# Kernel tuning notes

Hardware: AMD Instinct MI355X
Metric: run time of the kernel (lower is better)

## Reference

```python
import jax, jax.numpy as jnp
from jax import lax
import numpy as np

D_MODEL = 1024
BATCH = 8
SEQ = 2048
DEPTH = 1

MEM_LEN = 256
HEAD_DIM = 64
NSA_HEADS = 16
NSA_KV_GROUPS = 4
NSA_HPG = NSA_HEADS // NSA_KV_GROUPS
CMP_LEN = 32
CMP_STRIDE = 16
CMP_HIDDEN = 256
SEL_BLOCK = 64
SEL_TOPK = 8
WINDOW = 512
Q_BLOCK = 128
ROPE_THETA = 500000.0
ROPE_DIM = HEAD_DIM // 4
RNN_WIDTH = D_MODEL
RNN_BLOCKS = 16
RNN_BLOCK_DIM = RNN_WIDTH // RNN_BLOCKS
CONV_WIDTH = 4
RGLRU_C = 8.0
XATTN_HEADS = 4
XATTN_WIDTH = XATTN_HEADS * HEAD_DIM
D_FF = 4 * D_MODEL
N_BRANCHES = 3
RMS_EPS = 1e-6

NSA_Q = NSA_HEADS * HEAD_DIM
NSA_KV = NSA_KV_GROUPS * HEAD_DIM
NSA_GATES = NSA_HEADS * 3
IN_WIDTHS = (NSA_Q, NSA_KV, NSA_KV, NSA_KV, NSA_KV, NSA_KV, NSA_KV, NSA_GATES,
             RNN_WIDTH, RNN_WIDTH, XATTN_WIDTH, N_BRANCHES * D_MODEL)
D_IN = sum(IN_WIDTHS)


def rms_norm(x, g):
    xf = x.astype(jnp.float32)
    y = xf * lax.rsqrt(jnp.mean(xf * xf, axis=-1, keepdims=True) + RMS_EPS)
    return (y * g.astype(jnp.float32)).astype(x.dtype)


def masked_softmax(s, mask):
    s = jnp.where(mask, s.astype(jnp.float32), -jnp.inf)
    m = jnp.max(s, axis=-1, keepdims=True)
    m = jnp.where(jnp.isfinite(m), m, 0.0)
    e = jnp.exp(s - m)
    return e / jnp.maximum(jnp.sum(e, axis=-1, keepdims=True), 1e-30)


def rope_tables(pos):
    inv = 1.0 / (ROPE_THETA ** (jnp.arange(0, ROPE_DIM, 2, dtype=jnp.float32) / ROPE_DIM))
    ang = pos.astype(jnp.float32)[:, None] * inv[None, :]
    return jnp.cos(ang), jnp.sin(ang)


def apply_partial_rope(x, cos, sin):
    half = ROPE_DIM // 2
    xf = x.astype(jnp.float32)
    x1 = xf[..., :half]
    x2 = xf[..., half:ROPE_DIM]
    out = jnp.concatenate([x1 * cos - x2 * sin, x2 * cos + x1 * sin, xf[..., ROPE_DIM:]], axis=-1)
    return out.astype(x.dtype)


def cmp_to_sel_weights(n_cmp, n_sel):
    c0 = np.arange(n_cmp)[:, None] * CMP_STRIDE
    s0 = np.arange(n_sel)[None, :] * SEL_BLOCK
    ov = np.clip(np.minimum(c0 + CMP_LEN, s0 + SEL_BLOCK) - np.maximum(c0, s0), 0, None)
    return (ov / CMP_LEN).astype(np.float32)


def compress_blocks(kv, pos_emb, w1, w2):
    B, G, S, hd = kv.shape
    n_cmp = (S - CMP_LEN) // CMP_STRIDE + 1
    idx = jnp.arange(n_cmp)[:, None] * CMP_STRIDE + jnp.arange(CMP_LEN)[None, :]
    blocks = kv[:, :, idx, :] + pos_emb
    flat = blocks.reshape(B, G, n_cmp, CMP_LEN * hd)
    return jax.nn.gelu(flat @ w1) @ w2


def nsa_mixer(q, k_c, v_c, k_s, v_s, k_w, v_w, gates):
    B, G, Hg, S, hd = q.shape
    n_cmp = k_c.shape[2]
    n_sel = S // SEL_BLOCK
    n_top = min(SEL_TOPK, n_sel)
    nq = S // Q_BLOCK
    scale = HEAD_DIM ** -0.5
    c2s = jnp.asarray(cmp_to_sel_weights(n_cmp, n_sel))
    cmp_end = jnp.arange(n_cmp) * CMP_STRIDE + (CMP_LEN - 1)
    ks_blocks = k_s.reshape(B, G, n_sel, SEL_BLOCK, hd)
    vs_blocks = v_s.reshape(B, G, n_sel, SEL_BLOCK, hd)
    kw_pad = jnp.pad(k_w, ((0, 0), (0, 0), (WINDOW, 0), (0, 0)))
    vw_pad = jnp.pad(v_w, ((0, 0), (0, 0), (WINDOW, 0), (0, 0)))
    bi = jnp.arange(B)[:, None, None, None]
    gi = jnp.arange(G)[None, :, None, None]
    blk_ids = jnp.arange(n_sel)

    def block(args):
        i, q_b, g_b = args
        t = i * Q_BLOCK + jnp.arange(Q_BLOCK)
        s_c = jnp.einsum('bghqd,bgnd->bghqn', q_b, k_c) * scale
        p_c = masked_softmax(s_c, cmp_end[None, :] <= t[:, None])
        o_c = jnp.einsum('bghqn,bgnd->bghqd', p_c.astype(q_b.dtype), v_c)
        imp = jnp.einsum('bghqn,ns->bgqs', p_c, c2s)
        cur = (t // SEL_BLOCK)[:, None]
        forced = (blk_ids == 0) | (blk_ids == cur) | (blk_ids == cur - 1)
        future = blk_ids * SEL_BLOCK > t[:, None]
        imp = jnp.where(forced, jnp.inf, jnp.where(future, -jnp.inf, imp))
        _, idx = lax.top_k(imp, n_top)
        k_g = ks_blocks[bi, gi, idx]
        v_g = vs_blocks[bi, gi, idx]
        key_pos = (idx[..., None] * SEL_BLOCK + jnp.arange(SEL_BLOCK)).reshape(B, G, 1, Q_BLOCK, n_top * SEL_BLOCK)
        s_s = jnp.einsum('bghqd,bgqkld->bghqkl', q_b, k_g).reshape(B, G, Hg, Q_BLOCK, n_top * SEL_BLOCK) * scale
        p_s = masked_softmax(s_s, key_pos <= t[:, None])
        o_s = jnp.einsum('bghqkl,bgqkld->bghqd',
                         p_s.astype(q_b.dtype).reshape(B, G, Hg, Q_BLOCK, n_top, SEL_BLOCK), v_g)
        start = i * Q_BLOCK
        k_b = lax.dynamic_slice_in_dim(kw_pad, start, Q_BLOCK + WINDOW, axis=2)
        v_b = lax.dynamic_slice_in_dim(vw_pad, start, Q_BLOCK + WINDOW, axis=2)
        w_pos = start - WINDOW + jnp.arange(Q_BLOCK + WINDOW)
        mask_w = (w_pos[None, :] <= t[:, None]) & (w_pos[None, :] > t[:, None] - WINDOW)
        s_w = jnp.einsum('bghqd,bgkd->bghqk', q_b, k_b) * scale
        p_w = masked_softmax(s_w, mask_w)
        o_w = jnp.einsum('bghqk,bgkd->bghqd', p_w.astype(q_b.dtype), v_b)
        return g_b[..., 0:1] * o_c + g_b[..., 1:2] * o_s + g_b[..., 2:3] * o_w

    q_blocks = jnp.moveaxis(q.reshape(B, G, Hg, nq, Q_BLOCK, hd), 3, 0)
    g_blocks = jnp.moveaxis(gates.reshape(B, G, Hg, nq, Q_BLOCK, 3), 3, 0)
    out = lax.map(block, (jnp.arange(nq), q_blocks, g_blocks))
    out = jnp.moveaxis(out, 0, 3).reshape(B, G, Hg, S, hd)
    return out.transpose(0, 3, 1, 2, 4).reshape(B, S, G * Hg * hd)


def causal_depthwise_conv(x, w, b):
    S = x.shape[1]
    xp = jnp.pad(x, ((0, 0), (CONV_WIDTH - 1, 0), (0, 0)))
    y = b
    for k in range(CONV_WIDTH):
        y = y + xp[:, k:k + S, :] * w[k]
    return y


def rg_lru(xr, w_a, b_a, w_i, b_i, lam):
    B, S, C = xr.shape
    xb = xr.reshape(B, S, RNN_BLOCKS, RNN_BLOCK_DIM)
    r = jax.nn.sigmoid(jnp.einsum('bsnk,nkj->bsnj', xb, w_a).reshape(B, S, C) + b_a)
    gi = jax.nn.sigmoid(jnp.einsum('bsnk,nkj->bsnj', xb, w_i).reshape(B, S, C) + b_i)
    log_a = -RGLRU_C * r.astype(jnp.float32) * jax.nn.softplus(-lam.astype(jnp.float32))
    a = jnp.exp(log_a)
    mult = jnp.sqrt(-jnp.expm1(2.0 * log_a))
    u = mult * (gi * xr).astype(jnp.float32)

    def combine(c1, c2):
        a1, b1 = c1
        a2, b2 = c2
        return a1 * a2, a2 * b1 + b2

    _, h = lax.associative_scan(combine, (a, u), axis=1)
    return h.astype(xr.dtype)


def cross_attention(q_x, mem, g_mem, w_mem_kv, w_xo):
    B, S, _ = q_x.shape
    M = mem.shape[1]
    q = q_x.reshape(B, S, XATTN_HEADS, HEAD_DIM)
    kv = (rms_norm(mem, g_mem) @ w_mem_kv).reshape(B, M, 2, XATTN_HEADS, HEAD_DIM)
    s = jnp.einsum('bshd,bmhd->bhsm', q, kv[:, :, 0]) * (HEAD_DIM ** -0.5)
    p = jax.nn.softmax(s.astype(jnp.float32), axis=-1).astype(q.dtype)
    o = jnp.einsum('bhsm,bmhd->bshd', p, kv[:, :, 1]).reshape(B, S, XATTN_WIDTH)
    return o @ w_xo


def setup_inputs(seed: int = 0) -> dict:
    key = jax.random.key(seed)
    ks = jax.random.split(key, 32)
    L = DEPTH

    def nrm(k, shape, fan_in):
        return jax.random.normal(k, shape, jnp.float32) * (fan_in ** -0.5)

    def gain(k, shape):
        return 1.0 + 0.02 * jax.random.normal(k, shape, jnp.float32)

    def small(k, shape):
        return 0.02 * jax.random.normal(k, shape, jnp.float32)

    u = jax.random.uniform(ks[20], (L, RNN_WIDTH), jnp.float32, 0.9, 0.999) ** (1.0 / RGLRU_C)
    rg_lambda = jnp.log(u) - jnp.log1p(-u)
    return {
        "x": jax.random.normal(ks[0], (BATCH, SEQ, D_MODEL), jnp.float32),
        "mem": jax.random.normal(ks[1], (BATCH, MEM_LEN, D_MODEL), jnp.float32),
        "g_mix": gain(ks[2], (L, D_MODEL)),
        "w_in": nrm(ks[3], (L, D_MODEL, D_IN), D_MODEL),
        "cmp_pos_k": small(ks[4], (L, CMP_LEN, HEAD_DIM)),
        "cmp_pos_v": small(ks[5], (L, CMP_LEN, HEAD_DIM)),
        "w_cmp_k1": nrm(ks[6], (L, CMP_LEN * HEAD_DIM, CMP_HIDDEN), CMP_LEN * HEAD_DIM),
        "w_cmp_k2": nrm(ks[7], (L, CMP_HIDDEN, HEAD_DIM), CMP_HIDDEN),
        "w_cmp_v1": nrm(ks[8], (L, CMP_LEN * HEAD_DIM, CMP_HIDDEN), CMP_LEN * HEAD_DIM),
        "w_cmp_v2": nrm(ks[9], (L, CMP_HIDDEN, HEAD_DIM), CMP_HIDDEN),
        "conv_w": nrm(ks[10], (L, CONV_WIDTH, RNN_WIDTH), CONV_WIDTH),
        "conv_b": small(ks[11], (L, RNN_WIDTH)),
        "w_rg_a": nrm(ks[12], (L, RNN_BLOCKS, RNN_BLOCK_DIM, RNN_BLOCK_DIM), RNN_BLOCK_DIM),
        "b_rg_a": small(ks[13], (L, RNN_WIDTH)),
        "w_rg_i": nrm(ks[14], (L, RNN_BLOCKS, RNN_BLOCK_DIM, RNN_BLOCK_DIM), RNN_BLOCK_DIM),
        "b_rg_i": small(ks[15], (L, RNN_WIDTH)),
        "rg_lambda": rg_lambda,
        "g_mem": gain(ks[16], (L, D_MODEL)),
        "w_mem_kv": nrm(ks[17], (L, D_MODEL, 2 * XATTN_WIDTH), D_MODEL),
        "w_xo": nrm(ks[18], (L, XATTN_WIDTH, D_MODEL), XATTN_WIDTH),
        "w_o": nrm(ks[19], (L, D_MODEL, D_MODEL), D_MODEL),
        "g_mlp": gain(ks[21], (L, D_MODEL)),
        "w_up": nrm(ks[22], (L, D_MODEL, D_FF), D_MODEL),
        "w_down": nrm(ks[23], (L, D_FF, D_MODEL), D_FF),
        "g_final": gain(ks[24], (D_MODEL,)),
    }


def reference(x, mem, g_mix, w_in, cmp_pos_k, cmp_pos_v, w_cmp_k1, w_cmp_k2, w_cmp_v1, w_cmp_v2,
              conv_w, conv_b, w_rg_a, b_rg_a, w_rg_i, b_rg_i, rg_lambda, g_mem, w_mem_kv, w_xo,
              w_o, g_mlp, w_up, w_down, g_final):
    B, S, D = x.shape
    G, Hg, hd = NSA_KV_GROUPS, NSA_HPG, HEAD_DIM
    offsets = np.cumsum(IN_WIDTHS)[:-1].tolist()
    cos, sin = rope_tables(jnp.arange(S))
    n_cmp = (S - CMP_LEN) // CMP_STRIDE + 1
    cos_c, sin_c = rope_tables(jnp.arange(n_cmp) * CMP_STRIDE + (CMP_LEN - 1))

    def to_groups(t):
        return t.reshape(B, S, G, hd).transpose(0, 2, 1, 3)

    h = x
    for l in range(DEPTH):
        u = rms_norm(h, g_mix[l])
        z = u @ w_in[l]
        (q_n, kc_raw, vc_raw, k_s, v_s, k_w, v_w, nsa_g,
         x_rnn, g_rnn, q_x, merge_g) = jnp.split(z, offsets, axis=-1)

        q = q_n.reshape(B, S, G, Hg, hd).transpose(0, 2, 3, 1, 4)
        q = apply_partial_rope(q, cos, sin)
        k_s = apply_partial_rope(to_groups(k_s), cos, sin)
        k_w = apply_partial_rope(to_groups(k_w), cos, sin)
        k_c = compress_blocks(to_groups(kc_raw), cmp_pos_k[l], w_cmp_k1[l], w_cmp_k2[l])
        k_c = apply_partial_rope(k_c, cos_c, sin_c)
        v_c = compress_blocks(to_groups(vc_raw), cmp_pos_v[l], w_cmp_v1[l], w_cmp_v2[l])
# ... rest of the reference not shown
```

## Files before the change

kernel.hip:

```cpp
#include <hip/hip_runtime.h>
#include <hip/hip_cooperative_groups.h>
#include <cstdint>
#include <cstdio>
namespace cg = cooperative_groups;

#ifndef MULTI
#define MULTI 0
#endif

typedef unsigned short bf16_t;
typedef short bf16x8 __attribute__((ext_vector_type(8)));
typedef float f32x4 __attribute__((ext_vector_type(4)));
typedef __bf16 bfv2 __attribute__((ext_vector_type(2)));
typedef float f32x2 __attribute__((ext_vector_type(2)));
typedef unsigned u32x4 __attribute__((ext_vector_type(4)));
typedef unsigned u32x2 __attribute__((ext_vector_type(2)));
#define DEV __device__ __forceinline__
DEV int opaque_tid() { int t = threadIdx.x; asm volatile("" : "+v"(t)); return t; }
#define MFMA16(a, b, c) __builtin_amdgcn_mfma_f32_16x16x32_bf16((a), (b), (c), 0, 0, 0)

constexpr int T = 16384, S = 2048;
constexpr int ZW = 4480;
constexpr int C_Q = 0, C_KC = 1024, C_VC = 1280, C_KS = 1536, C_KW = 1792, C_XR = 2048, C_GR = 3072, C_QX = 4096, C_G = 4352;
constexpr int NCMP = 127;
// ... 38 lines not shown
DEV float lo_f(unsigned u) { return __uint_as_float(u << 16); }
DEV float hi_f(unsigned u) { return __uint_as_float(u & 0xffff0000u); }
DEV float sigm(float x) { return __builtin_amdgcn_rcpf(1.f + __expf(-x)); }
DEV float gelu_t(float x) {
    float y = 0.7978845608028654f * (x + 0.044715f * x * x * x);
    float e = __expf(2.f * y);
    float th = 1.f - 2.f * __builtin_amdgcn_rcpf(1.f + e);
    return 0.5f * x * (1.f + th);
}
DEV float wave_sum(float v) {
#pragma unroll
    for (int o = 32; o >= 1; o >>= 1) v += __shfl_xor(v, o);
    return v;
}

DEV int map_col(int mapid, int r) {
    if (mapid == 0) return r;
    if (mapid == 1) {
        if (r < 1536) return r;
        if (r < 1792) return 1536 + (r - 1536);
        if (r < 2048) return 2048 + (r - 1792);
        if (r < 3072) return 2608 + (r - 2048);
        if (r < 4096) return 3632 + (r - 3072);
        if (r < 4352) return 4656 + (r - 4096);
        if (r < 4400) return 2560 + (r - 4352);
        if (r < 4480) return -1;
        if (r < 4736) return 1792 + (r - 4480);
        return 2304 + (r - 4736);
    }
    int pn = r / 96, rem = r - pn * 96, wc = rem / 48, rem2 = rem - wc * 48, gidx = rem2 >> 4, cc = rem2 & 15;
    return 4912 + gidx * 1024 + pn * 32 + wc * 16 + cc;
}

DEV void transpose_tile(const float* __restrict__ src, int ld, bf16_t* __restrict__ dst, int K, int r0, int k0, int mapid, char* smem) {
    float* sm = (float*)smem;
    const int tid = threadIdx.x, lane = tid & 63, w = tid >> 6;
    __syncthreads();
    const int sc = map_col(mapid, r0 + lane);
#pragma unroll
    for (int i = 0; i < 16; ++i) {
        int kk = w + 4 * i;
        float v = sc >= 0 ? src[(size_t)(k0 + kk) * ld + sc] : 0.f;
        sm[kk * 65 + lane] = v;
    }
    __syncthreads();
    const int rr = tid >> 2, kq = (tid & 3) * 16;
    unsigned o[8];
#pragma unroll
    for (int e = 0; e < 8; ++e) o[e] = pk2(sm[(kq + 2 * e) * 65 + rr], sm[(kq + 2 * e + 1) * 65 + rr]);
    uint4* dp = (uint4*)(dst + (size_t)(r0 + rr) * K + k0 + kq);
    dp[0] = make_uint4(o[0], o[1], o[2], o[3]);
    dp[1] = make_uint4(o[4], o[5], o[6], o[7]);
}

template <bool OUTF32>
DEV void rownorm(const float* __restrict__ src, const float* __restrict__ g, bf16_t* dstb, float* dstf, int row) {
    const int lane = threadIdx.x & 63;
    const float4* sp = (const float4*)(src + (size_t)row * 1024);
    float4 v[4];
    float ss = 0.f;
#pragma unroll
    for (int i = 0; i < 4; ++i) { v[i] = sp[lane + 64 * i]; ss += v[i].x * v[i].x + v[i].y * v[i].y + v[i].z * v[i].z + v[i].w * v[i].w; }
    ss = wave_sum(ss);
    const float r = rsqrtf(ss * (1.0f / 1024.0f) + 1e-6f);
#pragma unroll
    for (int i = 0; i < 4; ++i) {
        float4 gg = ((const float4*)g)[lane + 64 * i];
        float a = v[i].x * r * gg.x, b = v[i].y * r * gg.y, c = v[i].z * r * gg.z, d = v[i].w * r * gg.w;
        if (OUTF32) ((float4*)(dstf + (size_t)row * 1024))[lane + 64 * i] = make_float4(a, b, c, d);
        else ((uint2*)(dstb + (size_t)row * 1024))[lane + 64 * i] = make_uint2(pk2(a, b), pk2(c, d));
    }
}

DEV void rope_job(float* ct, float* st, int job) {
    const int e = job * 256 + threadIdx.x;
    const int pos = e >> 3, i = e & 7;
    const double inv = exp(-(double)i * 0.125 * 13.122363377404328);
    const double ang = (double)pos * inv;
    const double kq = rint(ang * 0.6366197723675814);
    const double r = ang - kq * 1.5707963267948966;
    const double r2 = r * r;
    const double sn = r * (1.0 + r2 * (-1.0 / 6 + r2 * (1.0 / 120 + r2 * (-1.0 / 5040 + r2 * (1.0 / 362880 + r2 * (-1.0 / 39916800 + r2 * (1.0 / 6227020800.0)))))));
    const double cs = 1.0 + r2 * (-0.5 + r2 * (1.0 / 24 + r2 * (-1.0 / 720 + r2 * (1.0 / 40320 + r2 * (-1.0 / 3628800 + r2 * (1.0 / 479001600.0))))));
    const int q = ((int)kq) & 3;
    double s_, c_;
    if (q == 0) { s_ = sn; c_ = cs; } else if (q == 1) { s_ = cs; c_ = -sn; } else if (q == 2) { s_ = -sn; c_ = -cs; } else { s_ = -cs; c_ = sn; }
    ct[e] = (float)c_; st[e] = (float)s_;
}

struct ALPlain {
    const bf16_t* A; int lda;
    const char* base; unsigned off0;
    DEV void init(int row0, int lrow, int lk) { base = (const char*)(A + (size_t)row0 * lda); off0 = (unsigned)(lrow * lda + lk) * 2u; }
    DEV u32x4 load(int i, int k0) const { return *(const u32x4*)(base + (off0 + (unsigned)(i * 64 * lda) + (unsigned)(k0 * 2))); }
    DEV u32x4 fix(int, const u32x4& v, int) const { return v; }
};
struct ALCmp {
    const bf16_t* ZA; const float* spos; int colbase;
    unsigned roff[4]; int lk_;
    DEV void init(int row0, int lrow, int lk) {
        lk_ = lk;
#pragma unroll
        for (int i = 0; i < 4; ++i) {
            const int row = row0 + lrow + 32 * i;
            const int bg = row / NCMP, n = row - bg * NCMP, b = bg >> 2, g = bg & 3;
            roff[i] = row < NCROWS ? (unsigned)(((b * S + 16 * n) * ZW + colbase + g * 64 + lk) * 2) : 0xffffffffu;
        }
    }
    DEV u32x4 load(int i, int k0) const {
        if (roff[i] == 0xffffffffu) return (u32x4){0u, 0u, 0u, 0u};
        return *(const u32x4*)((const char*)ZA + (roff[i] + (unsigned)((k0 >> 6) * ZW * 2)));
    }
    DEV u32x4 fix(int i, const u32x4& v, int k0) const {
        if (roff[i] == 0xffffffffu) return v;
        const float4 p0 = *(const float4*)(spos + k0 + lk_), p1 = *(const float4*)(spos + k0 + lk_ + 4);
        u32x4 o;
        o.x = pk2(lo_f(v.x) + p0.x, hi_f(v.x) + p0.y); o.y = pk2(lo_f(v.y) + p0.z, hi_f(v.y) + p0.w);
        o.z = pk2(lo_f(v.z) + p1.x, hi_f(v.z) + p1.y); o.w = pk2(lo_f(v.w) + p1.z, hi_f(v.w) + p1.w);
        return o;
    }
};

template <int TM, int TN, bool SWAP, class AL, class EP>
DEV void gemm_tile(AL al, const bf16_t* __restrict__ Bt, int ldb, int K, int pm, int pn, const EP& ep, char* smem) {
    constexpr int BM = TM * 32, BN = TN * 32, NA = TM, NBB = TN;
    bf16_t* sA = (bf16_t*)smem;
    bf16_t* sB = sA + BM * 72;
    const int tid = opaque_tid(), wid = tid >> 6, lane = tid & 63, wr = wid >> 1, wc = wid & 1, fr = lane & 15, fq = lane >> 4;
    f32x4 acc[TM][TN];
#pragma unroll
    for (int m = 0; m < TM; ++m)
#pragma unroll
        for (int n = 0; n < TN; ++n) acc[m][n] = (f32x4){0.f, 0.f, 0.f, 0.f};
    const int lrow = tid >> 3, lk = (tid & 7) * 8;
    u32x4 ra[NA], rb[NBB];
    al.init(pm * BM, lrow, lk);
    const char* bbase = (const char*)(Bt + (size_t)(pn * BN) * ldb);
    const unsigned boff = (unsigned)(lrow * ldb + lk) * 2u;
#pragma unroll
    for (int i = 0; i < NA; ++i) ra[i] = al.load(i, 0);
#pragma unroll
    for (int i = 0; i < NBB; ++i) rb[i] = *(const u32x4*)(bbase + (boff + (unsigned)(i * 64 * ldb)));
    int nk = K >> 6;
    asm volatile("" : "+s"(nk));
    bf16_t* sWa = sA + lrow * 72 + lk;
    bf16_t* sWb = sB + lrow * 72 + lk;
    const bf16_t* sAr = sA + (wr * TM * 16 + fr) * 72 + fq * 8;
    const bf16_t* sBr = sB + (wc * TN * 16 + fr) * 72 + fq * 8;
#pragma unroll 1
    for (int kt = 0; kt < nk; ++kt) {
        __syncthreads();
#pragma unroll
        for (int i = 0; i < NA; ++i) *(u32x4*)(sWa + (32 * i) * 72) = al.fix(i, ra[i], kt * 64);
#pragma unroll
        for (int i = 0; i < NBB; ++i) *(u32x4*)(sWb + (32 * i) * 72) = rb[i];
        __syncthreads();
        if (kt + 1 < nk) {
            const int k0 = (kt + 1) * 64;
#pragma unroll
            for (int i = 0; i < NA; ++i) ra[i] = al.load(i, k0);
#pragma unroll
            for (int i = 0; i < NBB; ++i) rb[i] = *(const u32x4*)(bbase + (boff + (unsigned)(i * 64 * ldb) + (unsigned)(k0 * 2)));
        }
        __builtin_amdgcn_sched_barrier(0);
        __builtin_amdgcn_s_setprio(1);
#pragma unroll
        for (int ks = 0; ks < 2; ++ks) {
            bf16x8 bfr[TN];
#pragma unroll
            for (int n = 0; n < TN; ++n) bfr[n] = *(const bf16x8*)(sBr + (n * 16) * 72 + ks * 32);
#pragma unroll
            for (int m = 0; m < TM; ++m) {
                const bf16x8 af = *(const bf16x8*)(sAr + (m * 16) * 72 + ks * 32);
#pragma unroll
                for (int n = 0; n < TN; ++n) acc[m][n] = SWAP ? MFMA16(bfr[n], af, acc[m][n]) : MFMA16(af, bfr[n], acc[m][n]);
            }
        }
        __builtin_amdgcn_s_setprio(0);
    }
    ep.run(acc, pm * BM + wr * TM * 16, pn * BN + wc * TN * 16, fr, fq);
}

DEV uint2 pk4(const f32x4& a) { return make_uint2(pk2(a[0], a[1]), pk2(a[2], a[3])); }

template <bool SWAP>
struct EpiZA {
    bf16_t *ZA, *VST, *VWT; const float *ropec, *ropes;
    DEV void run(f32x4 (&acc)[8][4], int R0, int C0, int fr, int fq) const {
#pragma unroll
        for (int n = 0; n < 4; ++n) {
            const int col0 = C0 + n * 16;
#pragma unroll
            for (int m = 0; m < 8; ++m) {
                f32x4 a = acc[m][n];
                if (!SWAP) {
// ... 45 lines not shown
                }
            }
    }
};
struct EpiHid {
    bf16_t* H;
    DEV void run(f32x4 (&acc)[4][4], int R0, int C0, int fr, int fq) const {
#pragma unroll
        for (int n = 0; n < 4; ++n)
#pragma unroll
            for (int m = 0; m < 4; ++m) {
                const int c = C0 + n * 16 + 4 * fq, r = R0 + m * 16 + fr;
                f32x4 a = acc[m][n];
#pragma unroll
                for (int j = 0; j < 4; ++j) a[j] = gelu_t(a[j]);
                if (r < NCROWS) *(uint2*)(H + (size_t)r * 256 + c) = pk4(a);
            }
    }
};
template <int ACT>
struct EpiBf {
    bf16_t* O; int ldo;
    DEV void run(f32x4 (&acc)[8][4], int R0, int C0, int fr, int fq) const {
#pragma unroll
        for (int n = 0; n < 4; ++n)
#pragma unroll
            for (int m = 0; m < 8; ++m) {
                const int c = C0 + n * 16 + 4 * fq, r = R0 + m * 16 + fr;
                f32x4 a = acc[m][n];
                if (ACT == 1) {
#pragma unroll
                    for (int j = 0; j < 4; ++j) { const float v = fmaxf(a[j], 0.f); a[j] = v * v; }
                }
                *(uint2*)(O + (size_t)r * ldo + c) = pk4(a);
            }
    }
};
struct EpiRes {
    const float* R; float* O;
    DEV void run(f32x4 (&acc)[8][4], int R0, int C0, int fr, int fq) const {
#pragma unroll
        for (int n = 0; n < 4; ++n)
#pragma unroll
            for (int m = 0; m < 8; ++m) {
                const size_t o = (size_t)(R0 + m * 16 + fr) * 1024 + C0 + n * 16 + 4 * fq;
                const f32x4 r = *(const f32x4*)(R + o);
                *(f32x4*)(O + o) = r + acc[m][n];
            }
    }
};
struct EpiMerge {
    const bf16_t *ZA, *YX; bf16_t* Y;
    DEV void run(f32x4 (&acc)[8][3], int R0, int C0, int fr, int fq) const {
        const int ch = (C0 / 48) * 16 + 4 * fq;
#pragma unroll
        for (int m = 0; m < 8; ++m) {
            const size_t row = (size_t)(R0 + m * 16 + fr);
            const uint2 a = *(const uint2*)(ZA + row * ZW + C_Q + ch), b = *(const uint2*)(ZA + row * ZW + C_GR + ch), c = *(const uint2*)(YX + row * 1024 + ch);
            f32x4 y;
            y[0] = sigm(acc[m][0][0]) * lo_f(a.x) + sigm(acc[m][1][0]) * lo_f(b.x) + sigm(acc[m][2][0]) * lo_f(c.x);
            y[1] = sigm(acc[m][0][1]) * hi_f(a.x) + sigm(acc[m][1][1]) * hi_f(b.x) + sigm(acc[m][2][1]) * hi_f(c.x);
            y[2] = sigm(acc[m][0][2]) * lo_f(a.y) + sigm(acc[m][1][2]) * lo_f(b.y) + sigm(acc[m][2][2]) * lo_f(c.y);
            y[3] = sigm(acc[m][0][3]) * hi_f(a.y) + sigm(acc[m][1][3]) * hi_f(b.y) + sigm(acc[m][2][3]) * hi_f(c.y);
            *(uint2*)(Y + row * 1024 + ch) = pk4(y);
        }
    }
};

DEV bool tile_map(int idx, int NT, int& pm, int& pn) {
    const int x = idx & 7, pl = (idx >> 3) & 7, pmid = (idx >> 6) & 7, st = idx >> 9;
    pm = pmid * 8 + x;
    pn = st * 8 + pl;
    return pn < NT;
}
DEV int tile_count(int NT) { return ((NT + 7) / 8) * 512; }

DEV void cmp2_job(const Params& P, int job) {
    char* aux = (char*)P.out;
    const int lane = threadIdx.x & 63, w = threadIdx.x >> 6;
    const int wj = job * 4 + w;
    const int which = wj >= NCROWS ? 1 : 0;
    const int r = wj - which * NCROWS;
    const int bg = r / NCMP, n = r - bg * NCMP;
    const bf16_t* hid = (const bf16_t*)(aux + (which ? O_HIDV : O_HIDK)) + (size_t)r * 256;
    const float* w2 = which ? P.wv2 : P.wk2;
    float acc = 0.f;
#pragma unroll 8
    for (int k = 0; k < 256; ++k) acc += bf2f(hid[k]) * w2[k * 64 + lane];
    if (!which) {
        const int pos = 16 * n + 31, i = lane & 7;
        const float cs = ((const float*)(aux + O_ROPEC))[pos * 8 + i], sn = ((const float*)(aux + O_ROPES))[pos * 8 + i];
        const float pr = __shfl_xor(acc, 8);
        float o = acc;
        if (lane < 16) o = (lane & 8) ? (acc * cs + pr * sn) : (acc * cs - pr * sn);
        bf16_t* KC = (bf16_t*)(aux + O_KC);
        KC[((size_t)bg * 128 + n) * 64 + lane] = f2bf(o);
        if (n == NCMP - 1) KC[((size_t)bg * 128 + 127) * 64 + lane] = 0;
// ... 386 lines not shown
            const float inv = __builtin_amdgcn_rcpf(fmaxf(ps, 1e-30f));
            float bprev = 0.f;
#pragma unroll
            for (int kt = 0; kt < 8; ++kt) {
                s[kt] *= inv;
                const float a = s[kt][0] + s[kt][1] + s[kt][2] + 0.5f * s[kt][3];
                const float bq = 0.5f * s[kt][3];
                const float x = __shfl(bq, (lane + 48) & 63);
                const float y = __shfl(bprev, (lane + 48) & 63);
                sImp[(w * 32 + 16 * qt + fr) * 32 + 4 * kt + fq] = a + (fq > 0 ? x : y);
                bprev = bq;
            }
#pragma unroll
            for (int ks = 0; ks < 4; ++ks) {
                const f32x4 pa = s[2 * ks] * g0, pb = s[2 * ks + 1] * g0;
                const bf16x8 pf = mk8(pk2(pa[0], pa[1]), pk2(pa[2], pa[3]), pk2(pb[0], pb[1]), pk2(pb[2], pb[3]));
#pragma unroll
                for (int dt = 0; dt < 4; ++dt) {
                    const u32x2 v0 = *(const u32x2*)(sVt + (16 * dt + fr) * 136 + 32 * ks + 4 * fq);
                    const u32x2 v1 = *(const u32x2*)(sVt + (16 * dt + fr) * 136 + 32 * ks + 16 + 4 * fq);
                    tot[dt][qt] = MFMA16(mk8(v0.x, v0.y, v1.x, v1.y), pf, tot[dt][qt]);
                }
            }
            __builtin_amdgcn_sched_barrier(0);
        }
    }
#pragma unroll
    for (int qt = 0; qt < 2; ++qt) {
        bf16_t* op = (dry ? (bf16_t*)(P.ws + W_YX) + (size_t)(b * S + tq[qt]) * 1024 : ZA + (size_t)(b * S + tq[qt]) * ZW + C_Q) + head * 64 + 4 * fq;
#pragma unroll
        for (int dt = 0; dt < 4; ++dt) *(uint2*)(op + 16 * dt) = pk4(tot[dt][qt]);
    }
    __syncthreads();
    if (tid < 32) {
        const int t = t0 + tid, cur = t >> 6;
        for (int m = 0; m < 32; ++m) {
            const float v = ((sImp[(0 * 32 + tid) * 32 + m] + sImp[(1 * 32 + tid) * 32 + m]) + sImp[(2 * 32 + tid) * 32 + m]) + sImp[(3 * 32 + tid) * 32 + m];
            sImp[tid * 32 + m] = v;
        }
        unsigned sel = 0;
        for (int round = 0; round < 8; ++round) {
            float bv = -INFINITY; int bi = -1;
            for (int m = 0; m < 32; ++m) {
                if ((sel >> m) & 1u) continue;
                const bool forced = (m == 0) || (m == cur) || (m == cur - 1);
                const bool future = m * 64 > t;
                const float v = forced ? INFINITY : (future ? -INFINITY : sImp[tid * 32 + m]);
                if (v > bv) { bv = v; bi = m; }
            }
            if (bi < 0) break;
            sel |= 1u << bi;
        }
        sSel[tid] = sel;
        unsigned un = sel;
#pragma unroll
        for (int o = 16; o >= 1; o >>= 1) un |= __shfl_xor(un, o);
        if (tid == 0) sSel[32] = un;
    }
    __syncthreads();
    const unsigned uni = sSel[32];
    const int jmax = (t0 + 31) >> 6;
    {
        AttnAcc st; attn_init(st);
        const bf16_t* Kb = ZA + (size_t)(b * S) * ZW + C_KS + g * 64;
        const bf16_t* Vb = (const bf16_t*)(P.ws + W_VST) + (size_t)bg * 64 * S;
        unsigned rem = uni & ((2u << jmax) - 1u);
        u32x4 rk[2], rv[2];
        if (rem) { const int j0 = __builtin_ctz(rem); ld64(rk, Kb + (size_t)(j0 * 64) * ZW, ZW, tid); ld64(rv, Vb + j0 * 64, S, tid); }
#pragma unroll 1
        while (rem) {
            const int jb = __builtin_ctz(rem);
            rem &= rem - 1u;
            __syncthreads();
            st64(sK, rk, tid); st64(sVt, rv, tid);
            __syncthreads();
            if (rem) { const int jn = __builtin_ctz(rem); ld64(rk, Kb + (size_t)(jn * 64) * ZW, ZW, tid); ld64(rv, Vb + jn * 64, S, tid); }
            __builtin_amdgcn_sched_barrier(0);
            if (jb * 64 + 63 <= t0) {
                const float bo[2] = {((sSel[fr] >> jb) & 1u) ? 0.f : -INFINITY, ((sSel[16 + fr] >> jb) & 1u) ? 0.f : -INFINITY};
                attn_step_fast(sK, sVt, qf, st, bo, fr, fq);
            } else {
                MaskSel mf; mf.bit[0] = (sSel[fr] >> jb) & 1u; mf.bit[1] = (sSel[16 + fr] >> jb) & 1u; mf.t[0] = tq[0]; mf.t[1] = tq[1]; mf.k0 = jb * 64;
                attn_step(sK, sVt, 72, qf, st, mf, fr, fq);
            }
        }
        { LOAD_GATE(g1, 1) bf16_t* const op2[2] = {OUTP(0), OUTP(1)}; attn_fold_out(op2, st, g1); }
    }
    {
        AttnAcc st; attn_init(st);
        const bf16_t* Kb = ZA + (size_t)(b * S) * ZW + C_KW + g * 64;
// ... 73 lines not shown
            __builtin_amdgcn_fence(__ATOMIC_RELEASE, "agent");
            asm volatile("s_waitcnt vmcnt(0)" ::: "memory");
            const unsigned og = xb_add(&bar[XB_TOP], 1u);
            const unsigned tg = og / nx;
            if (og + 1u == (tg + 1u) * nx) xb_add(&bar[XB_TOPGEN], 1u);
            else XB_SPIN(xb_ld(&bar[XB_TOPGEN]) == tg, bar);
            __builtin_amdgcn_fence(__ATOMIC_ACQUIRE, "agent");
            xb_add(&bar[XB_XGEN(b.x)], 1u);
            asm volatile("s_waitcnt vmcnt(0)" ::: "memory");
        } else {
            XB_SPIN(xb_ld(&bar[XB_XGEN(b.x)]) == gen, bar);
            __builtin_amdgcn_fence(__ATOMIC_ACQUIRE, "agent");
            asm volatile("s_waitcnt vmcnt(0)" ::: "memory");
        }
    }
    __syncthreads();
}
constexpr size_t W_BAR = 252 * MiB;

constexpr int NPHASE = 11;
constexpr int SMEM_BYTES = 55296;

template <int PH, bool DRY = false>
DEV void run_phase(const Params& P, char* smem) {
    const int nb = gridDim.x, bid = blockIdx.x;
    char* aux = (char*)P.out;
    char* ws = P.ws;
    bf16_t* ZA = (bf16_t*)(ws + W_ZA);
    if (PH == 0) {
        for (int job = bid; job < 4800 + 4096 + 512 + 64; job += nb) {
            int j = job;
            if (j < 4800) {
                bool done = false;
#define TR(SRC, LD, DSTOFF, KK, NN, MAP)                                                                                       \
    if (!done) { const int nrt = (NN) / 64, nt = nrt * ((KK) / 64);                                                              \
        if (j < nt) { transpose_tile((SRC), (LD), (bf16_t*)(aux + (DSTOFF)), (KK), (j % nrt) * 64, (j / nrt) * 64, (MAP), smem); done = true; } else j -= nt; }
                TR(P.w_in, 7984, O_WTA, 1024, 4992, 1)
                TR(P.w_in, 7984, O_WTB, 1024, 3072, 2)
                TR(P.w_up, 4096, O_WTUP, 1024, 4096, 0)
                TR(P.w_down, 1024, O_WTDN, 4096, 1024, 0)
                TR(P.w_o, 1024, O_WTO, 1024, 1024, 0)
                TR(P.w_xo, 1024, O_WTXO, 256, 1024, 0)
                TR(P.w_mkv, 512, O_WTMKV, 1024, 512, 0)
                TR(P.wk1, 256, O_WTCK1, 2048, 256, 0)
                TR(P.wv1, 256, O_WTCV1, 2048, 256, 0)
#undef TR
                if (!done) {
                    if (j < 16) transpose_tile(P.w_a + j * 4096, 64, (bf16_t*)(aux + O_WAT) + j * 4096, 64, 0, 0, 0, smem);
                    else { j -= 16; transpose_tile(P.w_i + j * 4096, 64, (bf16_t*)(aux + O_WIT) + j * 4096, 64, 0, 0, 0, smem); }
                }
                continue;
            }
            j -= 4800;
            if (j < 4096) { rownorm<false>(P.x, P.g_mix, (bf16_t*)(ws + W_U), nullptr, j * 4 + (threadIdx.x >> 6)); continue; }
            j -= 4096;
            if (j < 512) { rownorm<false>(P.mem, P.g_mem, (bf16_t*)(aux + O_MEMN), nullptr, j * 4 + (threadIdx.x >> 6)); continue; }
            j -= 512;
            rope_job((float*)(aux + O_ROPEC), (float*)(aux + O_ROPES), j);
        }
    } else if (PH == 1) {
        const int nA = tile_count(39);
        for (int job = bid; job < 32 + nA; job += nb) {
            if (job < 32) {
                ALPlain al; al.A = (const bf16_t*)(aux + O_MEMN); al.lda = 1024;
                const int pm = job & 7, pn = job >> 3;
                if (pn < 2) { EpiMemKV<true> ep{(bf16_t*)(aux + O_MEMK), (bf16_t*)(aux + O_MEMVT)}; gemm_tile<8, 4, true>(al, (const bf16_t*)(aux + O_WTMKV), 1024, 1024, pm, pn, ep, smem); }
                else { EpiMemKV<false> ep{(bf16_t*)(aux + O_MEMK), (bf16_t*)(aux + O_MEMVT)}; gemm_tile<8, 4, false>(al, (const bf16_t*)(aux + O_WTMKV), 1024, 1024, pm, pn, ep, smem); }
            } else {
                int pm, pn;
                if (!tile_map(job - 32, 39, pm, pn)) continue;
                ALPlain al; al.A = (const bf16_t*)(ws + W_U); al.lda = 1024;
                if (pn < 35) { EpiZA<true> ep{ZA, (bf16_t*)(ws + W_VST), (bf16_t*)(ws + W_VWT), (const float*)(aux + O_ROPEC), (const float*)(aux + O_ROPES)};
                    gemm_tile<8, 4, true>(al, (const bf16_t*)(aux + O_WTA), 1024, 1024, pm, pn, ep, smem); }
                else { EpiZA<false> ep{ZA, (bf16_t*)(ws + W_VST), (bf16_t*)(ws + W_VWT), (const float*)(aux + O_ROPEC), (const float*)(aux + O_ROPES)};
                    gemm_tile<8, 4, false>(al, (const bf16_t*)(aux + O_WTA), 1024, 1024, pm, pn, ep, smem); }
            }
        }
    } else if (PH == 2) {
        for (int job = bid; job < 1280; job += nb) {
            if (job < 128) {
                const int j = job, which = j >> 6, pm = (j & 63) >> 1, pn = j & 1;
                float* sPos = (float*)(smem + 36864);
                __syncthreads();
                { const float* pg = which ? P.cpv : P.cpk; const int t8 = threadIdx.x * 8; *(float4*)(sPos + t8) = *(const float4*)(pg + t8); *(float4*)(sPos + t8 + 4) = *(const float4*)(pg + t8 + 4); }
                ALCmp al; al.ZA = ZA; al.spos = sPos; al.colbase = which ? C_VC : C_KC;
                EpiHid ep{(bf16_t*)(aux + (which ? O_HIDV : O_HIDK))};
                gemm_tile<4, 4, true>(al, (const bf16_t*)(aux + (which ? O_WTCV1 : O_WTCK1)), 2048, 2048, pm, pn, ep, smem);
            } else if (job < 640) rnn_job(P, job - 128, smem, DRY);
            else if (job < 1024) xattn_job(P, job - 640, smem, DRY);
            else if (job >= 1152) xattn_job(P, job - 1152 + 384, smem, DRY);
        }
    } else if (PH == 3) {
        for (int job = bid; job < 2032; job += nb) cmp2_job(P, job);
    } else if (PH == 4) {
        for (int job = bid; job < 2048 + 512; job += nb) {
            if (job < 2048) nsa_job(P, job, smem, DRY);
            else if (!DRY) {
                int pm, pn;
                if (!tile_map(job - 2048, 8, pm, pn)) continue;
                ALPlain al; al.A = ZA + C_QX; al.lda = ZW;
                EpiBf<0> ep{(bf16_t*)(ws + W_YX), 1024};
                gemm_tile<8, 4, true>(al, (const bf16_t*)(aux + O_WTXO), 256, 256, pm, pn, ep, smem);
            }
        }
    } else if (PH == 5) {
        for (int job = bid; job < tile_count(32); job += nb) {
            int pm, pn;
            if (!tile_map(job, 32, pm, pn)) continue;
            ALPlain al; al.A = (const bf16_t*)(ws + W_U); al.lda = 1024;
            EpiMerge ep{ZA, (const bf16_t*)(ws + W_YX), (bf16_t*)(ws + W_Y)};
            gemm_tile<8, 3, true>(al, (const bf16_t*)(aux + O_WTB), 1024, 1024, pm, pn, ep, smem);
        }
    } else if (PH == 6) {
        for (int job = bid; job < tile_count(8); job += nb) {
            int pm, pn;
            if (!tile_map(job, 8, pm, pn)) continue;
            ALPlain al; al.A = (const bf16_t*)(ws + W_Y); al.lda = 1024;
            EpiRes ep{P.x, (float*)(ws + W_H)};
            gemm_tile<8, 4, true>(al, (const bf16_t*)(aux + O_WTO), 1024, 1024, pm, pn, ep, smem);
        }
    } else if (PH == 7) {
        for (int job = bid; job < 4096; job += nb) rownorm<false>((const float*)(ws + W_H), P.g_mlp, (bf16_t*)(ws + W_VN), nullptr, job * 4 + (threadIdx.x >> 6));
    } else if (PH == 8) {
        for (int job = bid; job < tile_count(32); job += nb) {
            int pm, pn;
            if (!tile_map(job, 32, pm, pn)) continue;
            ALPlain al; al.A = (const bf16_t*)(ws + W_VN); al.lda = 1024;
            EpiBf<1> ep{(bf16_t*)(ws + W_HID), 4096};
            gemm_tile<8, 4, true>(al, (const bf16_t*)(aux + O_WTUP), 1024, 1024, pm, pn, ep, smem);
        }
    } else if (PH == 9) {
        for (int job = bid; job < tile_count(8); job += nb) {
            int pm, pn;
            if (!tile_map(job, 8, pm, pn)) continue;
            ALPlain al; al.A = (const bf16_t*)(ws + W_HID); al.lda = 4096;
            EpiRes ep{(const float*)(ws + W_H), (float*)(ws + W_H)};
            gemm_tile<8, 4, true>(al, (const bf16_t*)(aux + O_WTDN), 4096, 4096, pm, pn, ep, smem);
        }
    } else if (PH == 10) {
        for (int job = bid; job < 4096; job += nb) rownorm<true>((const float*)(ws + W_H), P.g_final, nullptr, P.out, job * 4 + (threadIdx.x >> 6));
    }
}

#if MULTI
template <int PH>
__global__ void __launch_bounds__(256, 2) phase_kernel(Params P) {
    __shared__ __attribute__((aligned(16))) char smem[SMEM_BYTES];
    run_phase<PH>(P, smem);
}
#else
__global__ void __launch_bounds__(256, 2) mega_kernel(Params P) {
    __shared__ __attribute__((aligned(16))) char smem[SMEM_BYTES];
    cg::grid_group grid = cg::this_grid();
    __shared__ uint4 xb_words;
    if (threadIdx.x == 0) xb_words = make_uint4(0u, 0u, 0u, 0u);
    __syncthreads();
    XcdBarrier xb = xcd_barrier_post((unsigned*)(P.ws + W_BAR), (volatile LAS unsigned*)&xb_words);
    if (P.ws == nullptr) grid.sync();
#ifndef REP
#define REP -1
#endif
#define GSYNC() xcd_barrier(xb)
#define PHASE(k) { if (REP == k && k != 9) { run_phase<k, true>(P, smem); GSYNC(); } run_phase<k>(P, smem); GSYNC(); }
    PHASE(0) PHASE(1) PHASE(2) PHASE(3) PHASE(4) PHASE(5) PHASE(6) PHASE(7) PHASE(8) PHASE(9)
    if (REP == 10) { run_phase<10>(P, smem); GSYNC(); }
    if (REP == 11) { GSYNC(); GSYNC(); GSYNC(); GSYNC(); GSYNC(); GSYNC(); GSYNC(); GSYNC(); GSYNC(); GSYNC(); }
    run_phase<10>(P, smem);
}
#endif

// ... 38 lines not shown
```

Before: 1.432 ms.

## Store GEMM operands in K-blocked 64-column panels and parallelize top-k selection

Activations (normed input, merged Y, MLP hidden, normed h) and transposed weights are now stored as K-major panels of 64 columns, so each GEMM k-step reads a contiguous 64-wide slab with a fixed row stride of 128 bytes. The goal is better cache and TLB locality, and fewer DRAM page and channel conflicts, in the large projection GEMMs. Separately, the NSA top-k block selection moves from a serial loop over 32 threads to a rank-based computation across all 256 threads using ballots. This reduces serial work per query tile, at the cost of more index arithmetic and extra barriers.

```diff
diff --git a/kernel.hip b/kernel.hip
--- a/kernel.hip
+++ b/kernel.hip
@@ -94,7 +94,7 @@
     return 4912 + gidx * 1024 + pn * 32 + wc * 16 + cc;
 }
 
-DEV void transpose_tile(const float* __restrict__ src, int ld, bf16_t* __restrict__ dst, int K, int r0, int k0, int mapid, char* smem) {
+DEV void transpose_tile(const float* __restrict__ src, int ld, bf16_t* __restrict__ dst, int K, int r0, int k0, int mapid, char* smem, int nblk = 0) {
     float* sm = (float*)smem;
     const int tid = threadIdx.x, lane = tid & 63, w = tid >> 6;
     __syncthreads();
@@ -110,13 +110,13 @@
     unsigned o[8];
 #pragma unroll
     for (int e = 0; e < 8; ++e) o[e] = pk2(sm[(kq + 2 * e) * 65 + rr], sm[(kq + 2 * e + 1) * 65 + rr]);
-    uint4* dp = (uint4*)(dst + (size_t)(r0 + rr) * K + k0 + kq);
+    uint4* dp = nblk ? (uint4*)(dst + (size_t)(k0 >> 6) * nblk * 64 + (size_t)(r0 + rr) * 64 + kq) : (uint4*)(dst + (size_t)(r0 + rr) * K + k0 + kq);
     dp[0] = make_uint4(o[0], o[1], o[2], o[3]);
     dp[1] = make_uint4(o[4], o[5], o[6], o[7]);
 }
 
 template <bool OUTF32>
-DEV void rownorm(const float* __restrict__ src, const float* __restrict__ g, bf16_t* dstb, float* dstf, int row) {
+DEV void rownorm(const float* __restrict__ src, const float* __restrict__ g, bf16_t* dstb, float* dstf, int row, bool blk = false) {
     const int lane = threadIdx.x & 63;
     const float4* sp = (const float4*)(src + (size_t)row * 1024);
     float4 v[4];
@@ -130,6 +130,7 @@
         float4 gg = ((const float4*)g)[lane + 64 * i];
         float a = v[i].x * r * gg.x, b = v[i].y * r * gg.y, c = v[i].z * r * gg.z, d = v[i].w * r * gg.w;
         if (OUTF32) ((float4*)(dstf + (size_t)row * 1024))[lane + 64 * i] = make_float4(a, b, c, d);
+        else if (blk) { const int col = 4 * (lane + 64 * i); *(uint2*)(dstb + (size_t)(col >> 6) * ((size_t)16384 * 64) + (size_t)row * 64 + (col & 63)) = make_uint2(pk2(a, b), pk2(c, d)); }
         else ((uint2*)(dstb + (size_t)row * 1024))[lane + 64 * i] = make_uint2(pk2(a, b), pk2(c, d));
     }
 }
@@ -151,10 +152,10 @@
 }
 
 struct ALPlain {
-    const bf16_t* A; int lda;
+    const bf16_t* A; int lda; int ks;
     const char* base; unsigned off0;
     DEV void init(int row0, int lrow, int lk) { base = (const char*)(A + (size_t)row0 * lda); off0 = (unsigned)(lrow * lda + lk) * 2u; }
-    DEV u32x4 load(int i, int k0) const { return *(const u32x4*)(base + (off0 + (unsigned)(i * 64 * lda) + (unsigned)(k0 * 2))); }
+    DEV u32x4 load(int i, int k0) const { return *(const u32x4*)(base + (off0 + (unsigned)(i * 64 * lda) + (unsigned)(k0 >> 6) * (unsigned)(ks * 2))); }
     DEV u32x4 fix(int, const u32x4& v, int) const { return v; }
 };
 struct ALCmp {
@@ -184,7 +185,7 @@
 };
 
 template <int TM, int TN, bool SWAP, class AL, class EP>
-DEV void gemm_tile(AL al, const bf16_t* __restrict__ Bt, int ldb, int K, int pm, int pn, const EP& ep, char* smem) {
+DEV void gemm_tile(AL al, const bf16_t* __restrict__ Bt, int ldb, int bks, int K, int pm, int pn, const EP& ep, char* smem) {
     constexpr int BM = TM * 32, BN = TN * 32, NA = TM, NBB = TN;
     bf16_t* sA = (bf16_t*)smem;
     bf16_t* sB = sA + BM * 72;
@@ -222,7 +223,7 @@
 #pragma unroll
             for (int i = 0; i < NA; ++i) ra[i] = al.load(i, k0);
 #pragma unroll
-            for (int i = 0; i < NBB; ++i) rb[i] = *(const u32x4*)(bbase + (boff + (unsigned)(i * 64 * ldb) + (unsigned)(k0 * 2)));
+            for (int i = 0; i < NBB; ++i) rb[i] = *(const u32x4*)(bbase + (boff + (unsigned)(i * 64 * ldb) + (unsigned)(k0 >> 6) * (unsigned)(bks * 2)));
         }
         __builtin_amdgcn_sched_barrier(0);
         __builtin_amdgcn_s_setprio(1);
@@ -334,7 +335,8 @@
 #pragma unroll
                     for (int j = 0; j < 4; ++j) { const float v = fmaxf(a[j], 0.f); a[j] = v * v; }
                 }
-                *(uint2*)(O + (size_t)r * ldo + c) = pk4(a);
+                if (ACT == 1) *(uint2*)(O + (size_t)(c >> 6) * ((size_t)16384 * 64) + (size_t)r * 64 + (c & 63)) = pk4(a);
+                else *(uint2*)(O + (size_t)r * ldo + c) = pk4(a);
             }
     }
 };
@@ -364,7 +366,7 @@
             y[1] = sigm(acc[m][0][1]) * hi_f(a.x) + sigm(acc[m][1][1]) * hi_f(b.x) + sigm(acc[m][2][1]) * hi_f(c.x);
             y[2] = sigm(acc[m][0][2]) * lo_f(a.y) + sigm(acc[m][1][2]) * lo_f(b.y) + sigm(acc[m][2][2]) * lo_f(c.y);
             y[3] = sigm(acc[m][0][3]) * hi_f(a.y) + sigm(acc[m][1][3]) * hi_f(b.y) + sigm(acc[m][2][3]) * hi_f(c.y);
-            *(uint2*)(Y + row * 1024 + ch) = pk4(y);
+            *(uint2*)(Y + (size_t)(ch >> 6) * ((size_t)16384 * 64) + row * 64 + (ch & 63)) = pk4(y);
         }
     }
 };
@@ -817,30 +819,40 @@
         for (int dt = 0; dt < 4; ++dt) *(uint2*)(op + 16 * dt) = pk4(tot[dt][qt]);
     }
     __syncthreads();
-    if (tid < 32) {
-        const int t = t0 + tid, cur = t >> 6;
-        for (int m = 0; m < 32; ++m) {
-            const float v = ((sImp[(0 * 32 + tid) * 32 + m] + sImp[(1 * 32 + tid) * 32 + m]) + sImp[(2 * 32 + tid) * 32 + m]) + sImp[(3 * 32 + tid) * 32 + m];
-            sImp[tid * 32 + m] = v;
-        }
-        unsigned sel = 0;
-        for (int round = 0; round < 8; ++round) {
-            float bv = -INFINITY; int bi = -1;
-            for (int m = 0; m < 32; ++m) {
-                if ((sel >> m) & 1u) continue;
-                const bool forced = (m == 0) || (m == cur) || (m == cur - 1);
-                const bool future = m * 64 > t;
-                const float v = forced ? INFINITY : (future ? -INFINITY : sImp[tid * 32 + m]);
-                if (v > bv) { bv = v; bi = m; }
-            }
-            if (bi < 0) break;
-            sel |= 1u << bi;
-        }
-        sSel[tid] = sel;
-        unsigned un = sel;
-#pragma unroll
-        for (int o = 16; o >= 1; o >>= 1) un |= __shfl_xor(un, o);
-        if (tid == 0) sSel[32] = un;
+    {
+        float myv[4];
+#pragma unroll
+        for (int i = 0; i < 4; ++i) {
+            const int pidx = tid + 256 * i, q = pidx >> 5, m = pidx & 31;
+            const int t = t0 + q, cur = t >> 6;
+            const float sum = ((sImp[(0 * 32 + q) * 32 + m] + sImp[(1 * 32 + q) * 32 + m]) + sImp[(2 * 32 + q) * 32 + m]) + sImp[(3 * 32 + q) * 32 + m];
+            const bool forced = (m == 0) || (m == cur) || (m == cur - 1);
+            const bool future = m * 64 > t;
+            myv[i] = forced ? INFINITY : (future ? -INFINITY : sum);
+        }
+        if (tid == 0) sSel[32] = 0u;
+        __syncthreads();
+#pragma unroll
+        for (int i = 0; i < 4; ++i) { const int pidx = tid + 256 * i; sImp[pidx] = myv[i]; }
+        __syncthreads();
+        unsigned wun = 0u;
+#pragma unroll
+        for (int i = 0; i < 4; ++i) {
+            const int pidx = tid + 256 * i, q = pidx >> 5, m = pidx & 31;
+            const float v = myv[i];
+            int rank = 0;
+#pragma unroll
+            for (int m2 = 0; m2 < 32; ++m2) {
+                const float o = sImp[q * 32 + m2];
+                rank += (o > v || (o == v && m2 < m)) ? 1 : 0;
+            }
+            const bool selb = (rank < 8) && (v > -INFINITY);
+            const unsigned long long bal = __ballot(selb);
+            const unsigned mk = (unsigned)(bal >> (32 * (lane >> 5)));
+            if ((lane & 31) == 0) sSel[q] = mk;
+            wun |= (unsigned)bal | (unsigned)(bal >> 32);
+        }
+        if (lane == 0) atomicOr(&sSel[32], wun);
     }
     __syncthreads();
     const unsigned uni = sSel[32];
@@ -980,18 +992,18 @@
             int j = job;
             if (j < 4800) {
                 bool done = false;
-#define TR(SRC, LD, DSTOFF, KK, NN, MAP)                                                                                       \
+#define TR(SRC, LD, DSTOFF, KK, NN, MAP, BLK)                                                                                  \
     if (!done) { const int nrt = (NN) / 64, nt = nrt * ((KK) / 64);                                                              \
-        if (j < nt) { transpose_tile((SRC), (LD), (bf16_t*)(aux + (DSTOFF)), (KK), (j % nrt) * 64, (j / nrt) * 64, (MAP), smem); done = true; } else j -= nt; }
-                TR(P.w_in, 7984, O_WTA, 1024, 4992, 1)
-                TR(P.w_in, 7984, O_WTB, 1024, 3072, 2)
-                TR(P.w_up, 4096, O_WTUP, 1024, 4096, 0)
-                TR(P.w_down, 1024, O_WTDN, 4096, 1024, 0)
-                TR(P.w_o, 1024, O_WTO, 1024, 1024, 0)
-                TR(P.w_xo, 1024, O_WTXO, 256, 1024, 0)
-                TR(P.w_mkv, 512, O_WTMKV, 1024, 512, 0)
-                TR(P.wk1, 256, O_WTCK1, 2048, 256, 0)
-                TR(P.wv1, 256, O_WTCV1, 2048, 256, 0)
+        if (j < nt) { transpose_tile((SRC), (LD), (bf16_t*)(aux + (DSTOFF)), (KK), (j % nrt) * 64, (j / nrt) * 64, (MAP), smem, (BLK) ? (NN) : 0); done = true; } else j -= nt; }
+                TR(P.w_in, 7984, O_WTA, 1024, 4992, 1, 1)
+                TR(P.w_in, 7984, O_WTB, 1024, 3072, 2, 1)
+                TR(P.w_up, 4096, O_WTUP, 1024, 4096, 0, 1)
+                TR(P.w_down, 1024, O_WTDN, 4096, 1024, 0, 1)
+                TR(P.w_o, 1024, O_WTO, 1024, 1024, 0, 1)
+                TR(P.w_xo, 1024, O_WTXO, 256, 1024, 0, 0)
+                TR(P.w_mkv, 512, O_WTMKV, 1024, 512, 0, 0)
+                TR(P.wk1, 256, O_WTCK1, 2048, 256, 0, 0)
+                TR(P.wv1, 256, O_WTCV1, 2048, 256, 0, 0)
 #undef TR
                 if (!done) {
                     if (j < 16) transpose_tile(P.w_a + j * 4096, 64, (bf16_t*)(aux + O_WAT) + j * 4096, 64, 0, 0, 0, smem);
@@ -1000,7 +1012,7 @@
                 continue;
             }
             j -= 4800;
-            if (j < 4096) { rownorm<false>(P.x, P.g_mix, (bf16_t*)(ws + W_U), nullptr, j * 4 + (threadIdx.x >> 6)); continue; }
+            if (j < 4096) { rownorm<false>(P.x, P.g_mix, (bf16_t*)(ws + W_U), nullptr, j * 4 + (threadIdx.x >> 6), true); continue; }
             j -= 4096;
             if (j < 512) { rownorm<false>(P.mem, P.g_mem, (bf16_t*)(aux + O_MEMN), nullptr, j * 4 + (threadIdx.x >> 6)); continue; }
             j -= 512;
@@ -1010,18 +1022,18 @@
         const int nA = tile_count(39);
         for (int job = bid; job < 32 + nA; job += nb) {
             if (job < 32) {
-                ALPlain al; al.A = (const bf16_t*)(aux + O_MEMN); al.lda = 1024;
+                ALPlain al; al.A = (const bf16_t*)(aux + O_MEMN); al.lda = 1024; al.ks = 64;
                 const int pm = job & 7, pn = job >> 3;
-                if (pn < 2) { EpiMemKV<true> ep{(bf16_t*)(aux + O_MEMK), (bf16_t*)(aux + O_MEMVT)}; gemm_tile<8, 4, true>(al, (const bf16_t*)(aux + O_WTMKV), 1024, 1024, pm, pn, ep, smem); }
-                else { EpiMemKV<false> ep{(bf16_t*)(aux + O_MEMK), (bf16_t*)(aux + O_MEMVT)}; gemm_tile<8, 4, false>(al, (const bf16_t*)(aux + O_WTMKV), 1024, 1024, pm, pn, ep, smem); }
+                if (pn < 2) { EpiMemKV<true> ep{(bf16_t*)(aux + O_MEMK), (bf16_t*)(aux + O_MEMVT)}; gemm_tile<8, 4, true>(al, (const bf16_t*)(aux + O_WTMKV), 1024, 64, 1024, pm, pn, ep, smem); }
+                else { EpiMemKV<false> ep{(bf16_t*)(aux + O_MEMK), (bf16_t*)(aux + O_MEMVT)}; gemm_tile<8, 4, false>(al, (const bf16_t*)(aux + O_WTMKV), 1024, 64, 1024, pm, pn, ep, smem); }
             } else {
                 int pm, pn;
                 if (!tile_map(job - 32, 39, pm, pn)) continue;
-                ALPlain al; al.A = (const bf16_t*)(ws + W_U); al.lda = 1024;
+                ALPlain al; al.A = (const bf16_t*)(ws + W_U); al.lda = 64; al.ks = 16384 * 64;
                 if (pn < 35) { EpiZA<true> ep{ZA, (bf16_t*)(ws + W_VST), (bf16_t*)(ws + W_VWT), (const float*)(aux + O_ROPEC), (const float*)(aux + O_ROPES)};
-                    gemm_tile<8, 4, true>(al, (const bf16_t*)(aux + O_WTA), 1024, 1024, pm, pn, ep, smem); }
+                    gemm_tile<8, 4, true>(al, (const bf16_t*)(aux + O_WTA), 64, 4992 * 64, 1024, pm, pn, ep, smem); }
                 else { EpiZA<false> ep{ZA, (bf16_t*)(ws + W_VST), (bf16_t*)(ws + W_VWT), (const float*)(aux + O_ROPEC), (const float*)(aux + O_ROPES)};
-                    gemm_tile<8, 4, false>(al, (const bf16_t*)(aux + O_WTA), 1024, 1024, pm, pn, ep, smem); }
+                    gemm_tile<8, 4, false>(al, (const bf16_t*)(aux + O_WTA), 64, 4992 * 64, 1024, pm, pn, ep, smem); }
             }
         }
     } else if (PH == 2) {
@@ -1033,7 +1045,7 @@
                 { const float* pg = which ? P.cpv : P.cpk; const int t8 = threadIdx.x * 8; *(float4*)(sPos + t8) = *(const float4*)(pg + t8); *(float4*)(sPos + t8 + 4) = *(const float4*)(pg + t8 + 4); }
                 ALCmp al; al.ZA = ZA; al.spos = sPos; al.colbase = which ? C_VC : C_KC;
                 EpiHid ep{(bf16_t*)(aux + (which ? O_HIDV : O_HIDK))};
-                gemm_tile<4, 4, true>(al, (const bf16_t*)(aux + (which ? O_WTCV1 : O_WTCK1)), 2048, 2048, pm, pn, ep, smem);
+                gemm_tile<4, 4, true>(al, (const bf16_t*)(aux + (which ? O_WTCV1 : O_WTCK1)), 2048, 64, 2048, pm, pn, ep, smem);
             } else if (job < 640) rnn_job(P, job - 128, smem, DRY);
             else if (job < 1024) xattn_job(P, job - 640, smem, DRY);
             else if (job >= 1152) xattn_job(P, job - 1152 + 384, smem, DRY);
@@ -1046,44 +1058,44 @@
             else if (!DRY) {
                 int pm, pn;
                 if (!tile_map(job - 2048, 8, pm, pn)) continue;
-                ALPlain al; al.A = ZA + C_QX; al.lda = ZW;
+                ALPlain al; al.A = ZA + C_QX; al.lda = ZW; al.ks = 64;
                 EpiBf<0> ep{(bf16_t*)(ws + W_YX), 1024};
-                gemm_tile<8, 4, true>(al, (const bf16_t*)(aux + O_WTXO), 256, 256, pm, pn, ep, smem);
+                gemm_tile<8, 4, true>(al, (const bf16_t*)(aux + O_WTXO), 256, 64, 256, pm, pn, ep, smem);
             }
         }
     } else if (PH == 5) {
         for (int job = bid; job < tile_count(32); job += nb) {
             int pm, pn;
             if (!tile_map(job, 32, pm, pn)) continue;
-            ALPlain al; al.A = (const bf16_t*)(ws + W_U); al.lda = 1024;
+            ALPlain al; al.A = (const bf16_t*)(ws + W_U); al.lda = 64; al.ks = 16384 * 64;
             EpiMerge ep{ZA, (const bf16_t*)(ws + W_YX), (bf16_t*)(ws + W_Y)};
-            gemm_tile<8, 3, true>(al, (const bf16_t*)(aux + O_WTB), 1024, 1024, pm, pn, ep, smem);
+            gemm_tile<8, 3, true>(al, (const bf16_t*)(aux + O_WTB), 64, 3072 * 64, 1024, pm, pn, ep, smem);
         }
     } else if (PH == 6) {
         for (int job = bid; job < tile_count(8); job += nb) {
             int pm, pn;
             if (!tile_map(job, 8, pm, pn)) continue;
-            ALPlain al; al.A = (const bf16_t*)(ws + W_Y); al.lda = 1024;
+            ALPlain al; al.A = (const bf16_t*)(ws + W_Y); al.lda = 64; al.ks = 16384 * 64;
             EpiRes ep{P.x, (float*)(ws + W_H)};
-            gemm_tile<8, 4, true>(al, (const bf16_t*)(aux + O_WTO), 1024, 1024, pm, pn, ep, smem);
+            gemm_tile<8, 4, true>(al, (const bf16_t*)(aux + O_WTO), 64, 1024 * 64, 1024, pm, pn, ep, smem);
         }
     } else if (PH == 7) {
-        for (int job = bid; job < 4096; job += nb) rownorm<false>((const float*)(ws + W_H), P.g_mlp, (bf16_t*)(ws + W_VN), nullptr, job * 4 + (threadIdx.x >> 6));
+        for (int job = bid; job < 4096; job += nb) rownorm<false>((const float*)(ws + W_H), P.g_mlp, (bf16_t*)(ws + W_VN), nullptr, job * 4 + (threadIdx.x >> 6), true);
     } else if (PH == 8) {
         for (int job = bid; job < tile_count(32); job += nb) {
             int pm, pn;
             if (!tile_map(job, 32, pm, pn)) continue;
-            ALPlain al; al.A = (const bf16_t*)(ws + W_VN); al.lda = 1024;
+            ALPlain al; al.A = (const bf16_t*)(ws + W_VN); al.lda = 64; al.ks = 16384 * 64;
             EpiBf<1> ep{(bf16_t*)(ws + W_HID), 4096};
-            gemm_tile<8, 4, true>(al, (const bf16_t*)(aux + O_WTUP), 1024, 1024, pm, pn, ep, smem);
+            gemm_tile<8, 4, true>(al, (const bf16_t*)(aux + O_WTUP), 64, 4096 * 64, 1024, pm, pn, ep, smem);
         }
     } else if (PH == 9) {
         for (int job = bid; job < tile_count(8); job += nb) {
             int pm, pn;
             if (!tile_map(job, 8, pm, pn)) continue;
-            ALPlain al; al.A = (const bf16_t*)(ws + W_HID); al.lda = 4096;
+            ALPlain al; al.A = (const bf16_t*)(ws + W_HID); al.lda = 64; al.ks = 16384 * 64;
             EpiRes ep{(const float*)(ws + W_H), (float*)(ws + W_H)};
-            gemm_tile<8, 4, true>(al, (const bf16_t*)(aux + O_WTDN), 4096, 4096, pm, pn, ep, smem);
+            gemm_tile<8, 4, true>(al, (const bf16_t*)(aux + O_WTDN), 64, 1024 * 64, 4096, pm, pn, ep, smem);
         }
     } else if (PH == 10) {
         for (int job = bid; job < 4096; job += nb) rownorm<true>((const float*)(ws + W_H), P.g_final, nullptr, P.out, job * 4 + (threadIdx.x >> 6));
```

Result: no change. 1.414 ms (-1.2%).
